# Kernel optimization log

Hardware: AMD Instinct MI355X
Metric: run time of the kernel (lower is better)

Reference implementation:

```python
"""Hybrid diffusion / flow-matching backbone block over latent tokens (2 layers).

Inputs:
  x      (BATCH, SEQ, D_MODEL)      noisy latent tokens, flattened grid (row = t // GRID_W, col = t % GRID_W)
  c      (BATCH, D_MODEL)           per-sample conditioning vector (adaLN)
  ctx    (BATCH, CTX_LEN, D_MODEL)  context tokens (un-noised prefix through the same layers)
  c_ctx  (D_MODEL,)                 learned constant conditioning vector for context tokens
  + per-layer weights
Output:
  (BATCH, SEQ, D_MODEL) latent stream after the final RMSNorm.

Layer 0: Conformer convolution module || multi-scale pooling mixer (one combined input
projection, channel groups concatenated into one output projection), then squared-ReLU MLP.
Layer 1: grouped-query attention with QK RMSNorm and 2-D axial rotary positions, latent queries
attend to all context keys + all latent keys in one softmax (128-query blocks), then MLP.
"""
import jax, jax.numpy as jnp
from jax import lax

D_MODEL = 2048
BATCH = 1
SEQ = 8192
DEPTH = 2

GRID_W = 64
CTX_LEN = 256
N_MOD = 6
EPS = 1e-6
D_CONV = D_MODEL // 2
CONV_WIDTH = 31
D_POOL = D_MODEL // 2
POOL_WINDOWS = (2, 4, 8, 16)
N_POOL_GROUPS = len(POOL_WINDOWS)
POOL_GROUP = D_POOL // N_POOL_GROUPS
D_IN0 = 2 * D_CONV + D_POOL
HEAD_DIM = 128
N_HEADS = D_MODEL // HEAD_DIM
N_KV_HEADS = 4
GROUP = N_HEADS // N_KV_HEADS
D_Q = N_HEADS * HEAD_DIM
D_KV = N_KV_HEADS * HEAD_DIM
Q_BLOCK = 128
ROPE_AXIS = HEAD_DIM // 2
ROPE_THETA = 10000.0
ATTN_SCALE = HEAD_DIM ** -0.5
D_FF = 4 * D_MODEL


def _rmsnorm(x, g=None):
    xf = x.astype(jnp.float32)
    y = (xf * lax.rsqrt(jnp.mean(xf * xf, axis=-1, keepdims=True) + EPS)).astype(x.dtype)
    return y if g is None else y * g


def _layernorm(x, g, b):
    xf = x.astype(jnp.float32)
    mu = jnp.mean(xf, axis=-1, keepdims=True)
    var = jnp.mean(jnp.square(xf - mu), axis=-1, keepdims=True)
    return ((xf - mu) * lax.rsqrt(var + EPS)).astype(x.dtype) * g + b


def _adaln(cond, w, b):
    return jnp.split(jax.nn.silu(cond) @ w + b, N_MOD, axis=-1)


def _modulate(h, shift, scale):
    return h * (1 + scale) + shift


def _conformer_conv(a, gate, conv_w, conv_b, ln_g, ln_b):
    u = a * jax.nn.sigmoid(gate)
    u = lax.conv_general_dilated(
        u, conv_w[:, None, :], window_strides=(1,),
        padding=((CONV_WIDTH // 2, CONV_WIDTH // 2),),
        dimension_numbers=("NWC", "WIO", "NWC"),
        feature_group_count=D_CONV) + conv_b
    return jax.nn.silu(_layernorm(u, ln_g, ln_b))


def _pool_mixer(u, pool_w, pool_scale):
    b, n, _ = u.shape
    uf = u.astype(jnp.float32)
    cs = jnp.concatenate([jnp.zeros((b, 1, D_POOL), jnp.float32), jnp.cumsum(uf, axis=1)], axis=1)
    t = jnp.arange(n)
    means = []
    for g, w in enumerate(POOL_WINDOWS):
        lo = jnp.maximum(t - w // 2, 0)
        hi = jnp.minimum(t - w // 2 + w, n)
        cs_g = cs[..., g * POOL_GROUP:(g + 1) * POOL_GROUP]
        cnt = (hi - lo).astype(jnp.float32)[None, :, None]
        means.append((jnp.take(cs_g, hi, axis=1) - jnp.take(cs_g, lo, axis=1)) / cnt)
    d = (jnp.concatenate(means, axis=-1) - uf).astype(u.dtype)
    d = d.reshape(b, n, N_POOL_GROUPS, POOL_GROUP)
    y = jnp.einsum("bngc,gcd->bngd", d, pool_w).reshape(b, n, D_POOL)
    return y * pool_scale


def _conv_pool_mixer(h, in_w, conv_w, conv_b, ln_g, ln_b, pool_w, pool_scale, out_w):
    a, gate, u = jnp.split(h @ in_w, [D_CONV, 2 * D_CONV], axis=-1)
    y = jnp.concatenate([_conformer_conv(a, gate, conv_w, conv_b, ln_g, ln_b),
                         _pool_mixer(u, pool_w, pool_scale)], axis=-1)
    return y @ out_w


def _rope_axis(xa, pos):
    half = ROPE_AXIS // 2
    freqs = ROPE_THETA ** (-jnp.arange(half, dtype=jnp.float32) / half)
    ang = pos[:, None] * freqs[None, :]
    cos = jnp.cos(ang)[None, :, None, :]
    sin = jnp.sin(ang)[None, :, None, :]
    x1 = xa[..., :half].astype(jnp.float32)
    x2 = xa[..., half:].astype(jnp.float32)
    return jnp.concatenate([x1 * cos - x2 * sin, x1 * sin + x2 * cos], axis=-1).astype(xa.dtype)


def _rope_2d(x, pos_row, pos_col):
    return jnp.concatenate([_rope_axis(x[..., :ROPE_AXIS], pos_row),
                            _rope_axis(x[..., ROPE_AXIS:], pos_col)], axis=-1)


def _gqa_block(qb, k, v):
    s = jnp.einsum("bkgqd,bksd->bkgqs", qb, k, preferred_element_type=jnp.float32) * ATTN_SCALE
    p = jax.nn.softmax(s, axis=-1).astype(v.dtype)
    return jnp.einsum("bkgqs,bksd->bkgqd", p, v)


def _attention_mixer(h, hc, pos_row, pos_col, qkv_w, q_norm_g, k_norm_g, out_w, with_ctx_out):
    b, n, _ = h.shape
    nc = hc.shape[1]
    q, k, v = jnp.split(h @ qkv_w, [D_Q, D_Q + D_KV], axis=-1)
    q = _rope_2d(_rmsnorm(q.reshape(b, n, N_HEADS, HEAD_DIM), q_norm_g), pos_row, pos_col)
    k = _rope_2d(_rmsnorm(k.reshape(b, n, N_KV_HEADS, HEAD_DIM), k_norm_g), pos_row, pos_col)
    v = v.reshape(b, n, N_KV_HEADS, HEAD_DIM)
    if with_ctx_out:
        qc, kc, vc = jnp.split(hc @ qkv_w, [D_Q, D_Q + D_KV], axis=-1)
    else:
        kc, vc = jnp.split(hc @ qkv_w[:, D_Q:], [D_KV], axis=-1)
    kc = _rmsnorm(kc.reshape(b, nc, N_KV_HEADS, HEAD_DIM), k_norm_g)
    vc = vc.reshape(b, nc, N_KV_HEADS, HEAD_DIM)
    k_all = jnp.concatenate([kc, k], axis=1).transpose(0, 2, 1, 3)
    v_all = jnp.concatenate([vc, v], axis=1).transpose(0, 2, 1, 3)
    nb = n // Q_BLOCK
    qb = q.reshape(b, nb, Q_BLOCK, N_KV_HEADS, GROUP, HEAD_DIM).transpose(1, 0, 3, 4, 2, 5)
    o = lax.map(lambda blk: _gqa_block(blk, k_all, v_all), qb)
    o = o.transpose(1, 0, 4, 2, 3, 5).reshape(b, n, D_Q)
    y = o @ out_w
    if with_ctx_out:
        qc = _rmsnorm(qc.reshape(b, nc, N_KV_HEADS, GROUP, HEAD_DIM), q_norm_g).transpose(0, 2, 3, 1, 4)
        oc = _gqa_block(qc, kc.transpose(0, 2, 1, 3), vc.transpose(0, 2, 1, 3))
        yc = oc.transpose(0, 3, 1, 2, 4).reshape(b, nc, D_Q) @ out_w
        return y, yc
    return y, None


def _sqrelu_mlp(h, w1, w2):
    return jnp.square(jax.nn.relu(h @ w1)) @ w2


def setup_inputs(seed: int = 0) -> dict:
    key = jax.random.key(seed)
    ks = jax.random.split(key, 32)

    def nrm(k, shape, s):
        return jax.random.normal(k, shape, jnp.float32) * s

    return {
        "x": nrm(ks[0], (BATCH, SEQ, D_MODEL), 1.0),
        "c": nrm(ks[1], (BATCH, D_MODEL), 1.0),
        "ctx": nrm(ks[2], (BATCH, CTX_LEN, D_MODEL), 1.0),
        "c_ctx": nrm(ks[3], (D_MODEL,), 1.0),
        "l0_ada_w": nrm(ks[4], (D_MODEL, N_MOD * D_MODEL), 0.5 * D_MODEL ** -0.5),
        "l0_ada_b": nrm(ks[5], (N_MOD * D_MODEL,), 0.02),
        "l0_in_w": nrm(ks[6], (D_MODEL, D_IN0), D_MODEL ** -0.5),
        "l0_conv_w": nrm(ks[7], (CONV_WIDTH, D_CONV), CONV_WIDTH ** -0.5),
        "l0_conv_b": nrm(ks[8], (D_CONV,), 0.02),
        "l0_conv_ln_g": 1.0 + nrm(ks[9], (D_CONV,), 0.05),
        "l0_conv_ln_b": nrm(ks[10], (D_CONV,), 0.02),
        "l0_pool_w": nrm(ks[11], (N_POOL_GROUPS, POOL_GROUP, POOL_GROUP), POOL_GROUP ** -0.5),
        "l0_pool_scale": 1.0 + nrm(ks[12], (D_POOL,), 0.1),
        "l0_out_w": nrm(ks[13], (D_CONV + D_POOL, D_MODEL), (D_CONV + D_POOL) ** -0.5),
        "l0_mlp_w1": nrm(ks[14], (D_MODEL, D_FF), D_MODEL ** -0.5),
        "l0_mlp_w2": nrm(ks[15], (D_FF, D_MODEL), D_FF ** -0.5),
        "l1_ada_w": nrm(ks[16], (D_MODEL, N_MOD * D_MODEL), 0.5 * D_MODEL ** -0.5),
        "l1_ada_b": nrm(ks[17], (N_MOD * D_MODEL,), 0.02),
        "l1_qkv_w": nrm(ks[18], (D_MODEL, D_Q + 2 * D_KV), D_MODEL ** -0.5),
        "l1_q_norm_g": 1.0 + nrm(ks[19], (HEAD_DIM,), 0.05),
        "l1_k_norm_g": 1.0 + nrm(ks[20], (HEAD_DIM,), 0.05),
        "l1_out_w": nrm(ks[21], (D_Q, D_MODEL), D_Q ** -0.5),
        "l1_mlp_w1": nrm(ks[22], (D_MODEL, D_FF), D_MODEL ** -0.5),
        "l1_mlp_w2": nrm(ks[23], (D_FF, D_MODEL), D_FF ** -0.5),
        "final_g": 1.0 + nrm(ks[24], (D_MODEL,), 0.05),
    }


def reference(x, c, ctx, c_ctx,
              l0_ada_w, l0_ada_b, l0_in_w, l0_conv_w, l0_conv_b, l0_conv_ln_g, l0_conv_ln_b,
              l0_pool_w, l0_pool_scale, l0_out_w, l0_mlp_w1, l0_mlp_w2,
              l1_ada_w, l1_ada_b, l1_qkv_w, l1_q_norm_g, l1_k_norm_g, l1_out_w,
              l1_mlp_w1, l1_mlp_w2, final_g):
    n = x.shape[1]
    rows = n // GRID_W
    pos_row = jnp.repeat(jnp.arange(rows), GRID_W).astype(jnp.float32)
    pos_col = jnp.tile(jnp.arange(GRID_W), rows).astype(jnp.float32)

    layers = (
        (l0_ada_w, l0_ada_b,
         (l0_in_w, l0_conv_w, l0_conv_b, l0_conv_ln_g, l0_conv_ln_b, l0_pool_w, l0_pool_scale, l0_out_w),
         l0_mlp_w1, l0_mlp_w2),
        (l1_ada_w, l1_ada_b,
         (l1_qkv_w, l1_q_norm_g, l1_k_norm_g, l1_out_w),
         l1_mlp_w1, l1_mlp_w2),
    )

    for i in range(DEPTH):
        ada_w, ada_b, mix_p, w1, w2 = layers[i]
        last = i == DEPTH - 1
        sh1, sc1, g1, sh2, sc2, g2 = [m[:, None, :] for m in _adaln(c, ada_w, ada_b)]
        csh1, csc1, cg1, csh2, csc2, cg2 = _adaln(c_ctx, ada_w, ada_b)
        h = _modulate(_rmsnorm(x), sh1, sc1)
        hc = _modulate(_rmsnorm(ctx), csh1, csc1)
        if i % 2 == 0:
            y = _conv_pool_mixer(h, *mix_p)
            yc = None if last else _conv_pool_mixer(hc, *mix_p)
        else:
            y, yc = _attention_mixer(h, hc, pos_row, pos_col, *mix_p, with_ctx_out=not last)
        x = x + g1 * y
        x = x + g2 * _sqrelu_mlp(_modulate(_rmsnorm(x), sh2, sc2), w1, w2)
        if not last:
            ctx = ctx + cg1 * yc
            ctx = ctx + cg2 * _sqrelu_mlp(_modulate(_rmsnorm(ctx), csh2, csc2), w1, w2)

    return _rmsnorm(x, final_g)
```

## Files before the change

kernel.hip:

```cpp
#include <hip/hip_runtime.h>
#include <hip/hip_cooperative_groups.h>
#include <hip/hip_bf16.h>
#include <cstdio>
#include <cstdint>
namespace cg = cooperative_groups;

#define LAS __attribute__((address_space(3)))
typedef unsigned short bf16_t;
typedef short bf16x8 __attribute__((ext_vector_type(8)));
typedef short s16x4 __attribute__((ext_vector_type(4)));
typedef float f32x4 __attribute__((ext_vector_type(4)));
typedef float f32x2 __attribute__((ext_vector_type(2)));
typedef float f32x16 __attribute__((ext_vector_type(16)));
typedef unsigned u32x4 __attribute__((ext_vector_type(4)));
typedef unsigned u32x2 __attribute__((ext_vector_type(2)));

constexpr int DM = 2048, SEQ = 8192, CTX = 256, MT = SEQ + CTX  , DFF = 8192, DIN = 3072;
constexpr int NMODV = 6 * DM;
constexpr float EPS = 1e-6f;

constexpr size_t MiB = 1u << 20;
constexpr size_t WS_BAR = 65536, WS_CTL_BYTES = 262144;
constexpr size_t WS_MODS = 1 * MiB;
constexpr size_t WS_WIN0 = 2 * MiB, WS_WOUT0 = 14 * MiB, WS_WUP0 = 22 * MiB, WS_WDN0 = 54 * MiB;
// ... 321 lines not shown
  for (int d0 = 0; d0 < 8; ++d0) { int cb = (d0 * 16 + hi * 8) * 2;
    bf16x8 b0 = *reinterpret_cast<const bf16x8*>((const char*)Ks + KSWZ(r32, cb));
    bf16x8 b1 = *reinterpret_cast<const bf16x8*>((const char*)Ks + KSWZ(32 + r32, cb));
    p0 = __builtin_amdgcn_mfma_f32_32x32x16_bf16(b0, qr[d0], p0, 0, 0, 0);
    p1 = __builtin_amdgcn_mfma_f32_32x32x16_bf16(b1, qr[d0], p1, 0, 0, 0); }
}
__device__ __forceinline__ int v_st(int k, int c) { const int kk = (k & ~0xC) | ((k & 4) << 1) | ((k & 8) >> 1); return ((kk >> 3) * 4 + (c >> 5)) * 512 + ((kk & 7) * 32 + (c & 31)) * 2; }
__device__ __forceinline__ int v_rd_base(int lane) { return ((lane & 3) << 3) | (((lane >> 2) & 3) << 6) | (((lane >> 4) & 1) << 5) | (((lane >> 5) & 1) << 8); }
constexpr int v_rd_off(int d0, int ks, int half) { return d0 * 512 + ks * 4096 + half * 2048; }
template <int OFF> __device__ __forceinline__ s16x4 tr_read(int vb) {
  s16x4 r; asm volatile("ds_read_b64_tr_b16 %0, %1 offset:%2" : "=&v"(r) : "v"(vb), "i"(OFF) : "memory"); return r;
}
template <int D0> __device__ __forceinline__ void pv_one(f32x16& od, int vb, bf16x8 pa0, bf16x8 pa1, bf16x8 pa2, bf16x8 pa3) {
  const s16x4 l0 = tr_read<v_rd_off(D0, 0, 0)>(vb), h0 = tr_read<v_rd_off(D0, 0, 1)>(vb), l1 = tr_read<v_rd_off(D0, 1, 0)>(vb), h1 = tr_read<v_rd_off(D0, 1, 1)>(vb);
  const s16x4 l2 = tr_read<v_rd_off(D0, 2, 0)>(vb), h2 = tr_read<v_rd_off(D0, 2, 1)>(vb), l3 = tr_read<v_rd_off(D0, 3, 0)>(vb), h3 = tr_read<v_rd_off(D0, 3, 1)>(vb);
  asm volatile("s_waitcnt lgkmcnt(0)" ::: "memory"); SBAR();
#define PK(L, H) (bf16x8){L[0], L[1], L[2], L[3], H[0], H[1], H[2], H[3]}
  od = __builtin_amdgcn_mfma_f32_32x32x16_bf16(pa0, PK(l0, h0), od, 0, 0, 0);
  od = __builtin_amdgcn_mfma_f32_32x32x16_bf16(pa1, PK(l1, h1), od, 0, 0, 0);
  od = __builtin_amdgcn_mfma_f32_32x32x16_bf16(pa2, PK(l2, h2), od, 0, 0, 0);
  od = __builtin_amdgcn_mfma_f32_32x32x16_bf16(pa3, PK(l3, h3), od, 0, 0, 0);
#undef PK
}
__device__ __forceinline__ void pv_d0(f32x16* o, int vb, bf16x8 pa0, bf16x8 pa1, bf16x8 pa2, bf16x8 pa3) {
  pv_one<0>(o[0], vb, pa0, pa1, pa2, pa3); pv_one<1>(o[1], vb, pa0, pa1, pa2, pa3); pv_one<2>(o[2], vb, pa0, pa1, pa2, pa3); pv_one<3>(o[3], vb, pa0, pa1, pa2, pa3);
}

__device__ __forceinline__ void attn_dense_body(const bf16* __restrict__ Qb, const bf16* __restrict__ Kh, const bf16* __restrict__ Vh,
                                                bf16* __restrict__ Ob, int seq, char* lds, const int tid) {
  const int wid = tid >> 6, lane = tid & 63, r32 = lane & 31, hi = lane >> 5;
  bf16* V_lds = (bf16*)lds; bf16* K_lds = (bf16*)(lds + 2 * SHM_V);
  float* ws = (float*)(lds + 2 * SHM_V + 2 * SHM_K) + wid * 64; float* li_l = ws; float* al_l = ws + 32;
  float m_reg = -1e30f, l_reg = 0; f32x16 o[4] = {}; bf16x8 qr[8];
  const bf16* Qw = Qb + (long)(wid * QBLK + r32) * LDQ + hi * 8;
#pragma unroll
  for (int d0 = 0; d0 < 8; ++d0) qr[d0] = ld8(Qw + d0 * 16);
  const int sr = tid >> 4, sc = (tid & 15) * 8, vst0 = v_st(sr, sc), vst1 = v_st(32 + sr, sc);
  const int vb0 = (int)(uintptr_t)V_lds + v_rd_base(lane);
  struct { bf16x8 vs0, vs1, ks0, ks1; } sr_[2];
#define SLOAD(i, k0) do { sr_[i].vs0 = ld8(&Vh[(long)((k0) + sr) * LDK + sc]); sr_[i].vs1 = ld8(&Vh[(long)((k0) + 32 + sr) * LDK + sc]); \
    sr_[i].ks0 = ld8(&Kh[(long)((k0) + sr) * LDK + sc]); sr_[i].ks1 = ld8(&Kh[(long)((k0) + 32 + sr) * LDK + sc]); } while (0)
#define SWRITE(b, i) do { *(bf16x8*)((char*)V_lds + (b) * SHM_V + vst0) = sr_[i].vs0;          \
    *(bf16x8*)((char*)V_lds + (b) * SHM_V + vst1) = sr_[i].vs1; int kc = sc * 2;               \
    *(bf16x8*)((char*)K_lds + (b) * SHM_K + KSWZ(sr, kc)) = sr_[i].ks0;                       \
    *(bf16x8*)((char*)K_lds + (b) * SHM_K + KSWZ(32 + sr, kc)) = sr_[i].ks1; } while (0)
#define SWAIT() asm volatile("s_waitcnt vmcnt(4)" ::: "memory")
#define RESC(a) do { if (__any((a) < 1.f)) { if (hi == 0) al_l[r32] = (a); asm volatile("s_waitcnt lgkmcnt(0)" ::: "memory"); \
    for (int d = 0; d < 4; ++d) for (int r = 0; r < 16; ++r) o[d][r] *= al_l[crow(r, hi)]; } } while (0)
  f32x16 pA0, pA1, pB0, pB1; float mnA, mnB, alA, alB; bf16x8 pa0, pa1, pa2, pa3; const int NT = seq / KVBLK;
  constexpr int SE = 0, SO = 1;
  SLOAD(SE, 0); asm volatile("s_waitcnt vmcnt(0)" ::: "memory"); SWRITE(0, SE); __syncthreads();
  qkt(pA0, pA1, K_lds, qr, r32, hi); partialSM(pA0, pA1, m_reg, mnA, alA);
  SLOAD(SO, KVBLK); if (2 < NT) SLOAD(SE, 2 * KVBLK);
  SWAIT(); SWRITE(1, SO); __syncthreads();
  for (int j = 1; j + 1 < NT; j += 2) {
    SBAR(); qkt(pB0, pB1, (bf16*)((char*)K_lds + SHM_K), qr, r32, hi);
    finishSM(pA0, pA1, alA, l_reg, pa0, pa1, pa2, pa3); SBAR();
    SLOAD(SO, (j + 2) * KVBLK); SBAR();
    pv_d0(o, vb0, pa0, pa1, pa2, pa3); partialSM(pB0, pB1, m_reg, mnB, alB);
    __syncthreads(); SWAIT(); SWRITE(0, SE);
    RESC(alB); __syncthreads();
    SBAR(); qkt(pA0, pA1, K_lds, qr, r32, hi);
    finishSM(pB0, pB1, alB, l_reg, pa0, pa1, pa2, pa3); SBAR();
    if (j + 3 < NT) SLOAD(SE, (j + 3) * KVBLK); SBAR();
    pv_d0(o, vb0 + (int)SHM_V, pa0, pa1, pa2, pa3); partialSM(pA0, pA1, m_reg, mnA, alA);
    __syncthreads(); SWAIT(); SWRITE(1, SO);
    RESC(alA); __syncthreads();
  }
  SBAR(); qkt(pB0, pB1, (bf16*)((char*)K_lds + SHM_K), qr, r32, hi);
  finishSM(pA0, pA1, alA, l_reg, pa0, pa1, pa2, pa3); SBAR();
  pv_d0(o, vb0, pa0, pa1, pa2, pa3); partialSM(pB0, pB1, m_reg, mnB, alB);
  __syncthreads(); RESC(alB);
  finishSM(pB0, pB1, alB, l_reg, pa0, pa1, pa2, pa3); SBAR();
  pv_d0(o, vb0 + (int)SHM_V, pa0, pa1, pa2, pa3);
  if (hi == 0) li_l[r32] = l_reg; asm volatile("s_waitcnt lgkmcnt(0)" ::: "memory");
  float rli[16];
#pragma unroll
  for (int r = 0; r < 16; ++r) rli[r] = __builtin_amdgcn_rcpf(li_l[crow(r, hi)]);
  bf16* Ow = Ob + (long)(wid * QBLK) * LDO;
#pragma unroll
  for (int r = 0; r < 16; ++r) { int orow = crow(r, hi);
    for (int d0 = 0; d0 < 4; ++d0) Ow[(long)orow * LDO + d0 * 32 + r32] = __float2bfloat16(o[d0][r] * rli[r]); }
  __syncthreads();
#undef SLOAD
#undef SWRITE
#undef SWAIT
#undef RESC
}
#undef KSWZ
#undef SBAR
}

#define XB_TMO      128
#define XB_XCNT(j)  (256  + 64 * (j))
#define XB_XSUB(j)  (1280 + 64 * (j))
#define XB_XGEN(j)  (2304 + 64 * (j))
#define XB_TOP      3328
#define XB_TOPGEN   3392
#define XCD_BAR_WORDS 3456
#define XB_SPIN_CAP (1u << 18)
__device__ __forceinline__ unsigned xb_ld(unsigned* p)              { return __hip_atomic_load(p, __ATOMIC_RELAXED, __HIP_MEMORY_SCOPE_AGENT); }
__device__ __forceinline__ unsigned xb_add(unsigned* p, unsigned v) { return __hip_atomic_fetch_add(p, v, __ATOMIC_RELAXED, __HIP_MEMORY_SCOPE_AGENT); }
__device__ __forceinline__ unsigned xb_xcc_id() { return (unsigned)__builtin_amdgcn_s_getreg((3 << 11) | 20) & 0xFu; }
#define XB_SPIN(cond, bar) do { unsigned _sp = 0; while (cond) { __builtin_amdgcn_s_sleep(1); \
    if ((++_sp & 255u) == 0u) { if (xb_ld(&(bar)[XB_TMO])) break; if (_sp > XB_SPIN_CAP) { atomicAdd(&(bar)[XB_TMO], 1u); break; } } } } while (0)
struct XcdBarrier { unsigned* bar; unsigned x; volatile LAS unsigned* st; };
__device__ __forceinline__ XcdBarrier xcd_barrier_post(unsigned* bar, volatile LAS unsigned* st) {
    XcdBarrier b; b.bar = bar; b.x = xb_xcc_id(); b.st = st;
    if (threadIdx.x == 0) (void)xb_add(&bar[XB_XCNT(b.x)], 1u);
    return b;
}
__device__ __forceinline__ void xcd_barrier_complete(unsigned* bar, unsigned x, unsigned& nloc, unsigned& nx) {
    const unsigned G = gridDim.x * gridDim.y * gridDim.z;
    unsigned sum, cnt, mine, sp = 0u;
    for (;;) {
        sum = 0u; cnt = 0u; mine = 0u;
#pragma unroll
        for (unsigned j = 0; j < 16; ++j) { const unsigned c = xb_ld(&bar[XB_XCNT(j)]); sum += c; cnt += (c > 0u) ? 1u : 0u; mine = (j == x) ? c : mine; }
        if (sum == G) break;
        __builtin_amdgcn_s_sleep(1);
        if ((++sp & 255u) == 0u) { if (xb_ld(&bar[XB_TMO])) break; if (sp > XB_SPIN_CAP) { atomicAdd(&bar[XB_TMO], 1u); break; } }
    }
    nloc = mine > 0u ? mine : 1u; nx = cnt > 0u ? cnt : 1u;
}
__device__ __forceinline__ void xcd_barrier(const XcdBarrier& b) {
    asm volatile("s_waitcnt vmcnt(0)" ::: "memory");
    __syncthreads();
    if (threadIdx.x == 0) {
        unsigned* bar = b.bar;
        __builtin_amdgcn_s_waitcnt(0);
        unsigned nloc = b.st[0], nx = b.st[1];
        if (nloc == 0u) { xcd_barrier_complete(bar, b.x, nloc, nx); b.st[0] = nloc; b.st[1] = nx; }
        const unsigned old = xb_add(&bar[XB_XSUB(b.x)], 1u);
        const unsigned gen = old / nloc;
        if (old + 1u == (gen + 1u) * nloc) {
            __builtin_amdgcn_fence(__ATOMIC_RELEASE, "agent");
            asm volatile("s_waitcnt vmcnt(0)" ::: "memory");
            const unsigned og = xb_add(&bar[XB_TOP], 1u);
            const unsigned tg = og / nx;
            if (og + 1u == (tg + 1u) * nx) xb_add(&bar[XB_TOPGEN], 1u);
            else XB_SPIN(xb_ld(&bar[XB_TOPGEN]) == tg, bar);
            __builtin_amdgcn_fence(__ATOMIC_ACQUIRE, "agent");
            xb_add(&bar[XB_XGEN(b.x)], 1u);
            asm volatile("s_waitcnt vmcnt(0)" ::: "memory");
        } else {
            XB_SPIN(xb_ld(&bar[XB_XGEN(b.x)]) == gen, bar);
            __builtin_amdgcn_fence(__ATOMIC_ACQUIRE, "agent");
            asm volatile("s_waitcnt vmcnt(0)" ::: "memory");
        }
    }
    __syncthreads();
}

__device__ __forceinline__ void transpose_item(const float* W, int K, int N, bf16_t* WT, int glu_perm, LAS float* scr, int item, int lane, const float* colscale = nullptr) {
    const int nblk = N / 32, kb = item / nblk, nb = item % nblk, k0 = 64 * kb, n0 = 32 * nb;
    int r0 = n0;
    if (glu_perm && n0 < 2048) { const int half = n0 >> 10, ch = n0 & 1023; r0 = (ch >> 7) * 256 + half * 128 + (ch & 127); }
    const int lr = lane >> 3, c4 = (lane & 7) * 4;
    f32x4 v[8];
#pragma unroll
    for (int i = 0; i < 8; ++i) v[i] = *(const f32x4*)(W + (size_t)(k0 + lr + 8 * i) * N + n0 + c4);
    const f32x4 csc = colscale ? *(const f32x4*)(colscale + n0 + c4) : (f32x4){1.f, 1.f, 1.f, 1.f};
#pragma unroll
    for (int i = 0; i < 8; ++i) { LAS float* d = scr + (lr + 8 * i) * 33 + c4; const f32x4 w = v[i] * csc; d[0] = w.x; d[1] = w.y; d[2] = w.z; d[3] = w.w; }
    asm volatile("s_waitcnt lgkmcnt(0)" ::: "memory");
    const int c = lane & 7;
#pragma unroll
    for (int j = 0; j < 4; ++j) { const int n = (lane >> 3) + 8 * j; const LAS float* sp = scr + (8 * c) * 33 + n;
        u32x4 o; o.x = cvt_pk_bf16(sp[0 * 33], sp[1 * 33]); o.y = cvt_pk_bf16(sp[2 * 33], sp[3 * 33]); o.z = cvt_pk_bf16(sp[4 * 33], sp[5 * 33]); o.w = cvt_pk_bf16(sp[6 * 33], sp[7 * 33]);
        *(u32x4*)(WT + (size_t)(r0 + n) * K + k0 + 8 * c) = o; }
    asm volatile("s_waitcnt lgkmcnt(0)" ::: "memory");
}

__device__ __forceinline__ void norm_finish(const f32x4 (&v)[8], const float* sh, const float* sc, bf16_t* orow, int lane) {
    float s = 0.f;
#pragma unroll
    for (int j = 0; j < 8; ++j) s += (v[j].x * v[j].x + v[j].y * v[j].y) + (v[j].z * v[j].z + v[j].w * v[j].w);
    const float rstd = 1.0f / sqrtf(wave_sum(s) * (1.f / DM) + EPS);
    u32x2* o8 = (u32x2*)orow + lane;
#pragma unroll
    for (int j = 0; j < 8; ++j) { const f32x4 a = ((const f32x4*)sc)[lane + 64 * j], b = ((const f32x4*)sh)[lane + 64 * j]; const f32x4 y = v[j] * rstd * (a + 1.0f) + b;
        u32x2 w; w.x = cvt_pk_bf16(y.x, y.y); w.y = cvt_pk_bf16(y.z, y.w); o8[64 * j] = w; }
}
__device__ __forceinline__ void norm_mod_row(const float* xrow, const float* sh, const float* sc, bf16_t* orow, int lane) {
    const f32x4* xr = (const f32x4*)xrow + lane; f32x4 v[8];
#pragma unroll
    for (int j = 0; j < 8; ++j) v[j] = xr[64 * j];
    norm_finish(v, sh, sc, orow, lane);
}
__device__ __forceinline__ void norm_mod_row_parts(const float* base, const float* gate, const float* part, int S, float* xout, const float* sh, const float* sc, bf16_t* orow, int lane) {
    f32x4 v[8], a[8];
#pragma unroll
    for (int j = 0; j < 8; ++j) { v[j] = ((const f32x4*)base)[lane + 64 * j]; a[j] = (f32x4){0.f, 0.f, 0.f, 0.f}; }
    for (int sl = 0; sl < S; ++sl) { const f32x4* pp = (const f32x4*)(part + (size_t)sl * 256 * DM) + lane;
#pragma unroll
        for (int j = 0; j < 8; ++j) a[j] += pp[64 * j]; }
#pragma unroll
    for (int j = 0; j < 8; ++j) { v[j] += ((const f32x4*)gate)[lane + 64 * j] * a[j]; ((f32x4*)xout)[lane + 64 * j] = v[j]; }
    norm_finish(v, sh, sc, orow, lane);
}

template <int W> __device__ __forceinline__ void pool_chunk(const float* U, bf16_t* Dd, int row0, int seq_lo, int seq_hi, int ch) {
    f32x2 in[W + 7];
#pragma unroll
    for (int i = 0; i < W + 7; ++i) { const int r = row0 - W / 2 + i; const bool ok = (r >= seq_lo) && (r < seq_hi);
        in[i] = ok ? *(const f32x2*)(U + (size_t)r * 1024 + ch) : (f32x2){0.f, 0.f}; }
#pragma unroll
    for (int o = 0; o < 8; ++o) { f32x2 s = {0.f, 0.f};
#pragma unroll
        for (int j = 0; j < W; ++j) s += in[o + j];
        const int t = row0 + o; const int lo = max(t - W / 2, seq_lo), hi = min(t - W / 2 + W, seq_hi); const float inv = 1.0f / (float)(hi - lo);
        const f32x2 d = s * inv - in[o + W / 2];
        *(unsigned*)(Dd + (size_t)t * 1024 + ch) = cvt_pk_bf16(d.x, d.y); }
}

struct Params { const float* in[25]; float* out; unsigned char* ws; };

__global__ void __launch_bounds__(512, 2) fwd_mega(Params p) {
    extern __shared__ __attribute__((aligned(16))) unsigned char lds_raw[];
    cg::grid_group grid = cg::this_grid();
    LAS unsigned char* lds = (LAS unsigned char*)lds_raw;
    const int G = gridDim.x, bx = blockIdx.x;
#define PHASE_BEGIN() int tid = threadIdx.x; asm volatile("" : "+v"(tid)); size_t wz_ = 0; asm volatile("" : "+s"(wz_)); unsigned char* ws = p.ws + wz_; \
    const int lane = tid & 63, wave = __builtin_amdgcn_readfirstlane(tid >> 6); const int gw = bx * 8 + wave, NGW = G * 8; (void)lane; (void)gw; (void)NGW; \
    float* MODS = (float*)(ws + WS_MODS); (void)MODS
#define DEFP(T, name, off) T* name = (T*)(ws + (off))
    volatile LAS unsigned* MISC = (volatile LAS unsigned*)(lds + 131072 + 320);
    if (threadIdx.x < 32) MISC[threadIdx.x] = 0u;
    __syncthreads();
    const XcdBarrier xbar = xcd_barrier_post((unsigned*)(p.ws + WS_BAR), MISC + 8);
#define GRID_BAR() xcd_barrier(xbar)
#define MOD(l, cnd, chunk) (MODS + ((l) * 2 + (cnd)) * NMODV + (chunk) * DM)

    {
        PHASE_BEGIN();
        LAS float* sS = (LAS float*)lds;
        LAS float* red = (LAS float*)(lds + 16384);
        for (int k = tid; k < DM; k += 512) { const float a = p.in[1][k], b = p.in[3][k]; sS[k] = a / (1.0f + expf(-a)); sS[DM + k] = b / (1.0f + expf(-b)); }
        __syncthreads();
        const int cgi = tid & 7, ks = tid >> 3;
        for (int item = bx; item < 768; item += G) {
            const int l = item / 384, col0 = (item % 384) * 32;
            const float* Wa = l ? p.in[16] : p.in[4]; const float* bvec = l ? p.in[17] : p.in[5];
            f32x4 a0 = {0.f, 0.f, 0.f, 0.f}, a1 = {0.f, 0.f, 0.f, 0.f};
            const float* wp = Wa + (size_t)(ks * 32) * NMODV + col0 + cgi * 4;
#pragma unroll 8
            for (int kk = 0; kk < 32; ++kk) { const f32x4 w = *(const f32x4*)(wp + (size_t)kk * NMODV); const float s0 = sS[ks * 32 + kk], s1 = sS[DM + ks * 32 + kk]; a0 += w * s0; a1 += w * s1; }
            *(LAS f32x4*)(red + (ks * 8 + cgi) * 8) = a0; *(LAS f32x4*)(red + (ks * 8 + cgi) * 8 + 4) = a1;
            __syncthreads();
            if (tid < 64) { float s = 0.f;
#pragma unroll 8
                for (int q = 0; q < 64; ++q) s += red[q * 64 + tid];
                const int cnd = (tid >> 2) & 1, colj = (tid >> 3) * 4 + (tid & 3);
                MODS[(l * 2 + cnd) * NMODV + col0 + colj] = s + bvec[col0 + colj]; }
            __syncthreads();
        }
        __syncthreads();
        LAS float* scr = (LAS float*)(lds + wave * 16384);
        constexpr int I_IN = 32 * 96, I_OUT = 32 * 64, I_UP = 32 * 256, I_DN = 128 * 64, I_PW = 4 * 8;
        constexpr int NITEMS = 2 * (I_IN + I_OUT + I_UP + I_DN) + 4 * I_PW;
        for (int it = gw; it < NITEMS; it += NGW) {
            int r = it;
            if (r < I_IN) { transpose_item(p.in[6], DM, DIN, (bf16_t*)(ws + WS_WIN0), 1, scr, r, lane); continue; } r -= I_IN;
            if (r < I_OUT) { transpose_item(p.in[13], DM, DM, (bf16_t*)(ws + WS_WOUT0), 0, scr, r, lane); continue; } r -= I_OUT;
            if (r < I_UP) { transpose_item(p.in[14], DM, DFF, (bf16_t*)(ws + WS_WUP0), 0, scr, r, lane); continue; } r -= I_UP;
            if (r < I_DN) { transpose_item(p.in[15], DFF, DM, (bf16_t*)(ws + WS_WDN0), 0, scr, r, lane); continue; } r -= I_DN;
            if (r < I_IN) { transpose_item(p.in[18], DM, DIN, (bf16_t*)(ws + WS_WQKV1), 0, scr, r, lane); continue; } r -= I_IN;
            if (r < I_OUT) { transpose_item(p.in[21], DM, DM, (bf16_t*)(ws + WS_WOUT1), 0, scr, r, lane); continue; } r -= I_OUT;
            if (r < I_UP) { transpose_item(p.in[22], DM, DFF, (bf16_t*)(ws + WS_WUP1), 0, scr, r, lane); continue; } r -= I_UP;
            if (r < I_DN) { transpose_item(p.in[23], DFF, DM, (bf16_t*)(ws + WS_WDN1), 0, scr, r, lane); continue; } r -= I_DN;
            { const int gidx = r / I_PW; transpose_item(p.in[11] + (size_t)gidx * 65536, 256, 256, (bf16_t*)(ws + WS_WPOOL) + (size_t)gidx * 65536, 0, scr, r % I_PW, lane, p.in[12] + gidx * 256); }
        }
    }
    grid.sync();

    {
        PHASE_BEGIN(); DEFP(bf16_t, XN, WS_XN);
        for (int row = gw; row < MT; row += NGW) {
            const bool isc = row >= SEQ;
            norm_mod_row(isc ? p.in[2] + (size_t)(row - SEQ) * DM : p.in[0] + (size_t)row * DM, MOD(0, isc ? 1 : 0, 0), MOD(0, isc ? 1 : 0, 1), XN + (size_t)row * DM, lane);
        }
    }
    GRID_BAR();

    {
        PHASE_BEGIN(); DEFP(bf16_t, XN, WS_XN); DEFP(bf16_t, W_IN0, WS_WIN0); DEFP(float, GLU, WS_GLU); DEFP(float, U, WS_U);
        pg8::Gemm g{XN, W_IN0, MT, DIN, DM, DM, DM, 0}; pg8::StaticOrder S; S.init(MT, DIN, DM, G, bx);
        pg8::EpiGlu E{GLU, U};
        pg8::gemm_phase<pg8::EpiGlu, pg8::StaticOrder, true, true>(lds, g, S, E, tid);
    }
    GRID_BAR();

    {
        PHASE_BEGIN(); DEFP(float, GLU, WS_GLU); DEFP(float, U, WS_U); DEFP(bf16_t, YC, WS_YC); DEFP(bf16_t, Dd, WS_D);
        const int ch = 2 * tid;
        f32x2 cw[31];
#pragma unroll
        for (int j = 0; j < 31; ++j) cw[j] = *(const f32x2*)(p.in[7] + j * 1024 + ch);
        const f32x2 cb = *(const f32x2*)(p.in[8] + ch), lg = *(const f32x2*)(p.in[9] + ch), lb = *(const f32x2*)(p.in[10] + ch);
        LAS float* red1 = (LAS float*)lds; LAS float* red2 = (LAS float*)(lds + 256);
        for (int chunk = bx; chunk < MT / 8; chunk += G) {
            const int row0 = chunk * 8; const int seq_lo = row0 < SEQ ? 0 : SEQ, seq_hi = row0 < SEQ ? SEQ : MT;
            f32x2 acc[8];
#pragma unroll
            for (int o = 0; o < 8; ++o) acc[o] = cb;
#pragma unroll
            for (int i = 0; i < 38; ++i) { const int r = row0 - 15 + i; const bool ok = (r >= seq_lo) && (r < seq_hi);
                const f32x2 xv = ok ? *(const f32x2*)(GLU + (size_t)r * 1024 + ch) : (f32x2){0.f, 0.f};
#pragma unroll
                for (int o = 0; o < 8; ++o) { const int j = i - o; if (j >= 0 && j < 31) acc[o] += xv * cw[j]; } }
            float s[8];
#pragma unroll
            for (int o = 0; o < 8; ++o) s[o] = wave_sum(acc[o].x + acc[o].y);
            if (lane == 0) {
#pragma unroll
                for (int o = 0; o < 8; ++o) red1[wave * 8 + o] = s[o]; }
            __syncthreads();
#pragma unroll
            for (int o = 0; o < 8; ++o) { float t = 0.f;
#pragma unroll
                for (int w = 0; w < 8; ++w) t += red1[w * 8 + o];
                const float mean = t * (1.f / 1024.f); acc[o] = acc[o] - mean; s[o] = wave_sum(acc[o].x * acc[o].x + acc[o].y * acc[o].y); }
            if (lane == 0) {
#pragma unroll
                for (int o = 0; o < 8; ++o) red2[wave * 8 + o] = s[o]; }
            __syncthreads();
#pragma unroll
            for (int o = 0; o < 8; ++o) { float t = 0.f;
#pragma unroll
                for (int w = 0; w < 8; ++w) t += red2[w * 8 + o];
                const float rstd = 1.0f / sqrtf(t * (1.f / 1024.f) + EPS);
                const f32x2 y = acc[o] * rstd * lg + lb;
                const float y0 = y.x * sigmoidf_(y.x), y1 = y.y * sigmoidf_(y.y);
                *(unsigned*)(YC + (size_t)(row0 + o) * DM + ch) = cvt_pk_bf16(y0, y1); }
            const int pg = wave >> 1;
            if (pg == 0) pool_chunk<2>(U, Dd, row0, seq_lo, seq_hi, ch);
            else if (pg == 1) pool_chunk<4>(U, Dd, row0, seq_lo, seq_hi, ch);
            else if (pg == 2) pool_chunk<8>(U, Dd, row0, seq_lo, seq_hi, ch);
            else pool_chunk<16>(U, Dd, row0, seq_lo, seq_hi, ch);
        }
    }
    GRID_BAR();

    {
        PHASE_BEGIN(); DEFP(bf16_t, Dd, WS_D); DEFP(bf16_t, W_POOL, WS_WPOOL); DEFP(bf16_t, YC, WS_YC);
        pg8::Gemm g{Dd, W_POOL, MT, 1024, 256, 1024, 256, 256}; pg8::StaticOrder S; S.init(MT, 1024, 256, G, bx);
        pg8::EpiBf16<0, false> E{YC, DM, 1024, nullptr};
        pg8::gemm_phase<pg8::EpiBf16<0, false>, pg8::StaticOrder, true, true>(lds, g, S, E, tid);
    }
    GRID_BAR();

    {
        PHASE_BEGIN(); DEFP(bf16_t, YC, WS_YC); DEFP(bf16_t, W_OUT0, WS_WOUT0); DEFP(float, XR, WS_XR); DEFP(float, PART, WS_PART);
        pg8::Gemm g{YC, W_OUT0, MT, DM, DM, DM, DM, 0}; pg8::SplitOrder S; S.init(SEQ, DM, DM, G, bx, 32, S_OUT0);
        pg8::EpiRes E{p.in[0], p.in[2], MOD(0, 0, 2), MOD(0, 1, 2), XR, PART};
        pg8::gemm_phase<pg8::EpiRes, pg8::SplitOrder, true, true>(lds, g, S, E, tid);
    }
    GRID_BAR();

    {
        PHASE_BEGIN(); DEFP(bf16_t, XN, WS_XN); DEFP(float, XR, WS_XR); DEFP(float, PART, WS_PART);
        for (int r = gw; r < MT; r += NGW) {
            if (r < CTX) { const int row = SEQ + r;
                norm_mod_row_parts(p.in[2] + (size_t)r * DM, MOD(0, 1, 2), PART + (size_t)r * DM, S_OUT0, XR + (size_t)row * DM, MOD(0, 1, 3), MOD(0, 1, 4), XN + (size_t)row * DM, lane);
            } else { const int row = r - CTX; norm_mod_row(XR + (size_t)row * DM, MOD(0, 0, 3), MOD(0, 0, 4), XN + (size_t)row * DM, lane); }
        }
    }
    GRID_BAR();

    {
        PHASE_BEGIN(); DEFP(bf16_t, XN, WS_XN); DEFP(bf16_t, W_UP0, WS_WUP0); DEFP(bf16_t, H, WS_R);
        pg8::Gemm g{XN, W_UP0, MT, DFF, DM, DM, DM, 0}; pg8::StaticOrder S; S.init(MT, DFF, DM, G, bx);
        pg8::EpiBf16<1, false> E{H, DFF, 0, nullptr};
        pg8::gemm_phase<pg8::EpiBf16<1, false>, pg8::StaticOrder, true, true>(lds, g, S, E, tid);
    }
    GRID_BAR();

    {
        PHASE_BEGIN(); DEFP(bf16_t, H, WS_R); DEFP(bf16_t, W_DN0, WS_WDN0); DEFP(float, XR, WS_XR); DEFP(float, PART, WS_PART);
        pg8::Gemm g{H, W_DN0, MT, DM, DFF, DFF, DFF, 0}; pg8::SplitOrder S; S.init(SEQ, DM, DFF, G, bx, 32, S_DN0);
        pg8::EpiRes E{XR, XR + (size_t)SEQ * DM, MOD(0, 0, 5), MOD(0, 1, 5), XR, PART};
        pg8::gemm_phase<pg8::EpiRes, pg8::SplitOrder, true, true>(lds, g, S, E, tid);
    }
    GRID_BAR();

    {
        PHASE_BEGIN(); DEFP(bf16_t, XN, WS_XN); DEFP(float, XR, WS_XR); DEFP(float, PART, WS_PART);
        for (int r = gw; r < MT; r += NGW) {
            if (r < CTX) { const int row = SEQ + r;
                norm_mod_row_parts(XR + (size_t)row * DM, MOD(0, 1, 5), PART + (size_t)r * DM, S_DN0, XR + (size_t)row * DM, MOD(1, 1, 0), MOD(1, 1, 1), XN + (size_t)row * DM, lane);
            } else { const int row = r - CTX; norm_mod_row(XR + (size_t)row * DM, MOD(1, 0, 0), MOD(1, 0, 1), XN + (size_t)row * DM, lane); }
        }
    }
    GRID_BAR();

    {
        PHASE_BEGIN(); DEFP(bf16_t, XN, WS_XN); DEFP(bf16_t, W_QKV1, WS_WQKV1); DEFP(float, QKVRAW, WS_QKVRAW);
        pg8::Gemm g{XN, W_QKV1, MT, DIN, DM, DM, DM, 0}; pg8::StaticOrder S; S.init(MT, DIN, DM, G, bx);
        pg8::EpiF32 E{QKVRAW, DIN};
        pg8::gemm_phase<pg8::EpiF32, pg8::StaticOrder, true, true>(lds, g, S, E, tid);
    }
    GRID_BAR();

    {
        PHASE_BEGIN(); DEFP(float, QKVRAW, WS_QKVRAW); DEFP(bf16_t, Qb, WS_Q); DEFP(bf16_t, Kb, WS_K); DEFP(bf16_t, Vb, WS_V);
        const int l31 = lane & 31, hsel = lane >> 5, d0 = 4 * l31, axis = l31 >> 4; const bool second = (l31 & 8) != 0;
        float freq[4];
#pragma unroll
        for (int c = 0; c < 4; ++c) freq[c] = exp2f(-(float)(((d0 & 31) + c)) * (13.287712379549449f / 32.0f));
        const f32x4 qg = *(const f32x4*)(p.in[19] + d0), kg = *(const f32x4*)(p.in[20] + d0);
        for (int row = gw; row < MT; row += NGW) {
            const bool isc = row >= SEQ; const f32x4* src = (const f32x4*)(QKVRAW + (size_t)row * DIN) + lane;
            f32x4 v[12];
#pragma unroll
            for (int j = 0; j < 12; ++j) v[j] = src[64 * j];
            f32x4 cs = {1.f, 1.f, 1.f, 1.f}, sn = {0.f, 0.f, 0.f, 0.f};
            if (!isc) { const float pos = (float)(axis == 0 ? (row >> 6) : (row & 63));
#pragma unroll
                for (int c = 0; c < 4; ++c) { const float ang = pos * freq[c]; cs[c] = cosf(ang); sn[c] = sinf(ang); } }
            const int krow = isc ? row - SEQ : CTX + row;
#pragma unroll
            for (int j = 0; j < 10; ++j) {
                if (j < 8 && isc) continue;
                float ss = (v[j].x * v[j].x + v[j].y * v[j].y) + (v[j].z * v[j].z + v[j].w * v[j].w);
#pragma unroll
                for (int o = 1; o < 32; o <<= 1) ss += __shfl_xor(ss, o);
                const float rstd = 1.0f / sqrtf(ss * (1.f / 128.f) + EPS);
                const f32x4 y = v[j] * rstd * (j < 8 ? qg : kg);
                f32x4 pr; pr.x = __shfl_xor(y.x, 8); pr.y = __shfl_xor(y.y, 8); pr.z = __shfl_xor(y.z, 8); pr.w = __shfl_xor(y.w, 8);
                const f32x4 o4 = second ? (pr * sn + y * cs) : (y * cs - pr * sn);
                u32x2 w; w.x = cvt_pk_bf16(o4.x, o4.y); w.y = cvt_pk_bf16(o4.z, o4.w);
                if (j < 8) *(u32x2*)(Qb + (size_t)row * DM + (2 * j + hsel) * 128 + d0) = w;
                else *(u32x2*)(Kb + (size_t)krow * 512 + (2 * (j - 8) + hsel) * 128 + d0) = w;
            }
#pragma unroll
            for (int j = 10; j < 12; ++j) { u32x2 w; w.x = cvt_pk_bf16(v[j].x, v[j].y); w.y = cvt_pk_bf16(v[j].z, v[j].w);
                *(u32x2*)(Vb + (size_t)krow * 512 + (2 * (j - 10) + hsel) * 128 + d0) = w; }
        }
    }
    GRID_BAR();

    {
        PHASE_BEGIN(); DEFP(bf16_t, Qb, WS_Q); DEFP(bf16_t, Kb, WS_K); DEFP(bf16_t, Vb, WS_V); DEFP(bf16_t, Ob, WS_O);
        const int vcu = (G % 8 == 0) ? (bx % 8) * (G / 8) + bx / 8 : bx;
        for (int uidx = vcu; uidx < 16 * 32; uidx += G) {
            const int h = uidx >> 5, qb = uidx & 31, kvh = h >> 2;
            att::attn_dense_body((const att::bf16*)Qb + (size_t)qb * 256 * DM + h * 128, (const att::bf16*)Kb + kvh * 128, (const att::bf16*)Vb + kvh * 128,
                                 (att::bf16*)Ob + (size_t)qb * 256 * DM + h * 128, MT, (char*)lds_raw, tid);
        }
    }
    GRID_BAR();

    {
        PHASE_BEGIN(); DEFP(bf16_t, Ob, WS_O); DEFP(bf16_t, W_OUT1, WS_WOUT1); DEFP(float, XR, WS_XR);
        pg8::Gemm g{Ob, W_OUT1, SEQ, DM, DM, DM, DM, 0}; pg8::StaticOrder S; S.init(SEQ, DM, DM, G, bx);
        pg8::EpiRes E{XR, XR, MOD(1, 0, 2), MOD(1, 0, 2), XR, nullptr};
        pg8::gemm_phase<pg8::EpiRes, pg8::StaticOrder, true, true>(lds, g, S, E, tid);
    }
    GRID_BAR();

    {
        PHASE_BEGIN(); DEFP(bf16_t, XN, WS_XN); DEFP(float, XR, WS_XR);
        for (int row = gw; row < SEQ; row += NGW) norm_mod_row(XR + (size_t)row * DM, MOD(1, 0, 3), MOD(1, 0, 4), XN + (size_t)row * DM, lane);
    }
    GRID_BAR();

    {
        PHASE_BEGIN(); DEFP(bf16_t, XN, WS_XN); DEFP(bf16_t, W_UP1, WS_WUP1); DEFP(bf16_t, H, WS_R);
        pg8::Gemm g{XN, W_UP1, SEQ, DFF, DM, DM, DM, 0}; pg8::StaticOrder S; S.init(SEQ, DFF, DM, G, bx);
        pg8::EpiBf16<1, false> E{H, DFF, 0, nullptr};
        pg8::gemm_phase<pg8::EpiBf16<1, false>, pg8::StaticOrder, true, true>(lds, g, S, E, tid);
    }
    GRID_BAR();

    {
        PHASE_BEGIN(); DEFP(bf16_t, H, WS_R); DEFP(bf16_t, W_DN1, WS_WDN1); DEFP(float, XR, WS_XR);
        pg8::Gemm g{H, W_DN1, SEQ, DM, DFF, DFF, DFF, 0}; pg8::StaticOrder S; S.init(SEQ, DM, DFF, G, bx);
        pg8::EpiRes E{XR, XR, MOD(1, 0, 5), MOD(1, 0, 5), XR, nullptr};
        pg8::gemm_phase<pg8::EpiRes, pg8::StaticOrder, true, true>(lds, g, S, E, tid);
    }
    GRID_BAR();

    {
        PHASE_BEGIN(); DEFP(float, XR, WS_XR);
        for (int row = gw; row < SEQ; row += NGW) {
            const f32x4* xr = (const f32x4*)(XR + (size_t)row * DM) + lane; f32x4 v[8]; float s = 0.f;
#pragma unroll
            for (int j = 0; j < 8; ++j) { v[j] = xr[64 * j]; s += (v[j].x * v[j].x + v[j].y * v[j].y) + (v[j].z * v[j].z + v[j].w * v[j].w); }
            const float rstd = 1.0f / sqrtf(wave_sum(s) * (1.f / DM) + EPS);
            f32x4* o = (f32x4*)(p.out + (size_t)row * DM) + lane;
#pragma unroll
            for (int j = 0; j < 8; ++j) o[64 * j] = v[j] * rstd * ((const f32x4*)p.in[24])[lane + 64 * j];
        }
    }
#undef MOD
#undef GRID_BAR
}

extern "C" void kernel_launch(void* const* d_in, const int* in_sizes, int n_in, void* d_out, int out_size, void* d_ws, size_t ws_size, hipStream_t stream) {
    static int grid = 0;
    if (grid == 0) {
        if (n_in != 25 || ws_size < WS_END) { fprintf(stderr, "kernel_launch: n_in %d ws %zu (need 25, >= %zu)\n", n_in, ws_size, (size_t)WS_END); }
        int dev = 0, cus = 0, per_cu = 0;
        hipGetDevice(&dev);
        hipDeviceGetAttribute(&cus, hipDeviceAttributeMultiprocessorCount, dev);
        hipFuncSetAttribute((const void*)fwd_mega, hipFuncAttributeMaxDynamicSharedMemorySize, LDS_BYTES);
        hipOccupancyMaxActiveBlocksPerMultiprocessor(&per_cu, (const void*)fwd_mega, 512, LDS_BYTES);
        (void)hipGetLastError();
        if (per_cu < 1) { fprintf(stderr, "kernel_launch: occupancy query says %d blocks per CU\n", per_cu); per_cu = 1; }
        grid = cus;
    }
    (void)hipMemsetAsync(d_ws, 0, WS_CTL_BYTES, stream);
    Params p{};
    for (int i = 0; i < 25; ++i) p.in[i] = (const float*)d_in[i];
    p.out = (float*)d_out; p.ws = (unsigned char*)d_ws;
    void* args[] = {&p};
    hipError_t e = hipLaunchCooperativeKernel((const void*)fwd_mega, dim3(grid), dim3(512), args, LDS_BYTES, stream);
    if (e != hipSuccess) fprintf(stderr, "cooperative launch failed: %s (grid %d)\n", hipGetErrorString(e), grid);
}
```

Measured before the change: 2.380 ms.

## Defer weight conversions and layer-1 adaLN into idle blocks of later GEMM phases

The upfront phase that transposed and converted every fp32 weight matrix to bf16 now converts only the weights needed by the first GEMM. The remaining conversions, and the layer-1 adaLN projection, move into later GEMM phases. They run on the blocks left without a tile in the last wave (bx >= nwg % G), each just before that weight is first used. The conversion loop also software-pipelines its global loads, prefetching the next item before storing the current one. This hides conversion work in tail idle time, at the cost of relying on tail imbalance and possibly lengthening phases if the idle blocks are too few for the deferred work.

```diff
diff --git a/kernel.hip b/kernel.hip
--- a/kernel.hip
+++ b/kernel.hip
@@ -497,24 +497,70 @@
     __syncthreads();
 }
 
-__device__ __forceinline__ void transpose_item(const float* W, int K, int N, bf16_t* WT, int glu_perm, LAS float* scr, int item, int lane, const float* colscale = nullptr) {
-    const int nblk = N / 32, kb = item / nblk, nb = item % nblk, k0 = 64 * kb, n0 = 32 * nb;
+struct Params { const float* in[25]; float* out; unsigned char* ws; };
+
+constexpr int CI_IN = 32 * 96, CI_OUT = 32 * 64, CI_UP = 32 * 256, CI_DN = 128 * 64, CI_PW = 32;
+constexpr int CV_IN0 = 0, CV_POOL = CV_IN0 + CI_IN, CV_OUT0 = CV_POOL + 4 * CI_PW, CV_UP0 = CV_OUT0 + CI_OUT, CV_DN0 = CV_UP0 + CI_UP,
+              CV_QKV1 = CV_DN0 + CI_DN, CV_OUT1 = CV_QKV1 + CI_IN, CV_UP1 = CV_OUT1 + CI_OUT, CV_DN1 = CV_UP1 + CI_UP, CV_END = CV_DN1 + CI_DN;
+struct CvtMat { const float* W; bf16_t* WT; const float* cs; int K, N, glu; };
+__device__ __forceinline__ void cvt_load(const CvtMat& d, int item, int lane, f32x4 (&v)[8]) {
+    const int nblk = d.N / 32, kb = item / nblk, nb = item % nblk, k0 = 64 * kb, n0 = 32 * nb, lr = lane >> 3, c4 = (lane & 7) * 4;
+#pragma unroll
+    for (int i = 0; i < 8; ++i) v[i] = *(const f32x4*)(d.W + (size_t)(k0 + lr + 8 * i) * d.N + n0 + c4);
+}
+__device__ __forceinline__ void cvt_to_lds(const CvtMat& d, int item, int lane, const f32x4 (&v)[8], LAS float* scr) {
+    const int nblk = d.N / 32, nb = item % nblk, n0 = 32 * nb, lr = lane >> 3, c4 = (lane & 7) * 4;
+    const f32x4 csc = d.cs ? *(const f32x4*)(d.cs + n0 + c4) : (f32x4){1.f, 1.f, 1.f, 1.f};
+#pragma unroll
+    for (int i = 0; i < 8; ++i) { LAS float* q = scr + (lr + 8 * i) * 33 + c4; const f32x4 w = v[i] * csc; q[0] = w.x; q[1] = w.y; q[2] = w.z; q[3] = w.w; }
+}
+__device__ __forceinline__ void cvt_store(const CvtMat& d, int item, int lane, const LAS float* scr) {
+    const int nblk = d.N / 32, kb = item / nblk, nb = item % nblk, k0 = 64 * kb, n0 = 32 * nb;
     int r0 = n0;
-    if (glu_perm && n0 < 2048) { const int half = n0 >> 10, ch = n0 & 1023; r0 = (ch >> 7) * 256 + half * 128 + (ch & 127); }
-    const int lr = lane >> 3, c4 = (lane & 7) * 4;
-    f32x4 v[8];
-#pragma unroll
-    for (int i = 0; i < 8; ++i) v[i] = *(const f32x4*)(W + (size_t)(k0 + lr + 8 * i) * N + n0 + c4);
-    const f32x4 csc = colscale ? *(const f32x4*)(colscale + n0 + c4) : (f32x4){1.f, 1.f, 1.f, 1.f};
-#pragma unroll
-    for (int i = 0; i < 8; ++i) { LAS float* d = scr + (lr + 8 * i) * 33 + c4; const f32x4 w = v[i] * csc; d[0] = w.x; d[1] = w.y; d[2] = w.z; d[3] = w.w; }
-    asm volatile("s_waitcnt lgkmcnt(0)" ::: "memory");
+    if (d.glu && n0 < 2048) { const int half = n0 >> 10, ch = n0 & 1023; r0 = (ch >> 7) * 256 + half * 128 + (ch & 127); }
     const int c = lane & 7;
 #pragma unroll
     for (int j = 0; j < 4; ++j) { const int n = (lane >> 3) + 8 * j; const LAS float* sp = scr + (8 * c) * 33 + n;
         u32x4 o; o.x = cvt_pk_bf16(sp[0 * 33], sp[1 * 33]); o.y = cvt_pk_bf16(sp[2 * 33], sp[3 * 33]); o.z = cvt_pk_bf16(sp[4 * 33], sp[5 * 33]); o.w = cvt_pk_bf16(sp[6 * 33], sp[7 * 33]);
-        *(u32x4*)(WT + (size_t)(r0 + n) * K + k0 + 8 * c) = o; }
-    asm volatile("s_waitcnt lgkmcnt(0)" ::: "memory");
+        *(u32x4*)(d.WT + (size_t)(r0 + n) * d.K + k0 + 8 * c) = o; }
+}
+__device__ __forceinline__ void cvt_matrix(const CvtMat& d, int nitems, int off, int widx, int wstride, LAS float* scr, int lane) {
+    int it = (widx + wstride - (off % wstride)) % wstride; if (it >= nitems) return;
+    f32x4 v[8]; cvt_load(d, it, lane, v);
+    for (;;) {
+        cvt_to_lds(d, it, lane, v, scr);
+        const int nx = it + wstride; const bool more = nx < nitems;
+        if (more) cvt_load(d, nx, lane, v);
+        asm volatile("s_waitcnt lgkmcnt(0)" ::: "memory");
+        cvt_store(d, it, lane, scr);
+        asm volatile("s_waitcnt lgkmcnt(0)" ::: "memory");
+        if (!more) break;
+        it = nx;
+    }
+}
+__device__ __forceinline__ void adaln_items(const Params& p, float* MODS, LAS unsigned char* lds, int l, int bidx, int bstride, int tid) {
+    LAS float* sS = (LAS float*)lds;
+    LAS float* red = (LAS float*)(lds + 16384);
+    __syncthreads();
+    for (int k = tid; k < DM; k += 512) { const float a = p.in[1][k], b = p.in[3][k]; sS[k] = a / (1.0f + expf(-a)); sS[DM + k] = b / (1.0f + expf(-b)); }
+    __syncthreads();
+    const int cgi = tid & 7, ks = tid >> 3;
+    const float* Wa = l ? p.in[16] : p.in[4]; const float* bvec = l ? p.in[17] : p.in[5];
+    for (int item = bidx; item < 384; item += bstride) {
+        const int col0 = item * 32;
+        f32x4 a0 = {0.f, 0.f, 0.f, 0.f}, a1 = {0.f, 0.f, 0.f, 0.f};
+        const float* wp = Wa + (size_t)(ks * 32) * NMODV + col0 + cgi * 4;
+#pragma unroll 8
+        for (int kk = 0; kk < 32; ++kk) { const f32x4 w = *(const f32x4*)(wp + (size_t)kk * NMODV); const float s0 = sS[ks * 32 + kk], s1 = sS[DM + ks * 32 + kk]; a0 += w * s0; a1 += w * s1; }
+        *(LAS f32x4*)(red + (ks * 8 + cgi) * 8) = a0; *(LAS f32x4*)(red + (ks * 8 + cgi) * 8 + 4) = a1;
+        __syncthreads();
+        if (tid < 64) { float sm = 0.f;
+#pragma unroll 8
+            for (int q = 0; q < 64; ++q) sm += red[q * 64 + tid];
+            const int cnd = (tid >> 2) & 1, colj = (tid >> 3) * 4 + (tid & 3);
+            MODS[(l * 2 + cnd) * NMODV + col0 + colj] = sm + bvec[col0 + colj]; }
+        __syncthreads();
+    }
 }
 
 __device__ __forceinline__ void norm_finish(const f32x4 (&v)[8], const float* sh, const float* sc, bf16_t* orow, int lane) {
@@ -558,8 +604,6 @@
         const f32x2 d = s * inv - in[o + W / 2];
         *(unsigned*)(Dd + (size_t)t * 1024 + ch) = cvt_pk_bf16(d.x, d.y); }
 }
-
-struct Params { const float* in[25]; float* out; unsigned char* ws; };
 
 __global__ void __launch_bounds__(512, 2) fwd_mega(Params p) {
     extern __shared__ __attribute__((aligned(16))) unsigned char lds_raw[];
@@ -579,43 +623,10 @@
 
     {
         PHASE_BEGIN();
-        LAS float* sS = (LAS float*)lds;
-        LAS float* red = (LAS float*)(lds + 16384);
-        for (int k = tid; k < DM; k += 512) { const float a = p.in[1][k], b = p.in[3][k]; sS[k] = a / (1.0f + expf(-a)); sS[DM + k] = b / (1.0f + expf(-b)); }
-        __syncthreads();
-        const int cgi = tid & 7, ks = tid >> 3;
-        for (int item = bx; item < 768; item += G) {
-            const int l = item / 384, col0 = (item % 384) * 32;
-            const float* Wa = l ? p.in[16] : p.in[4]; const float* bvec = l ? p.in[17] : p.in[5];
-            f32x4 a0 = {0.f, 0.f, 0.f, 0.f}, a1 = {0.f, 0.f, 0.f, 0.f};
-            const float* wp = Wa + (size_t)(ks * 32) * NMODV + col0 + cgi * 4;
-#pragma unroll 8
-            for (int kk = 0; kk < 32; ++kk) { const f32x4 w = *(const f32x4*)(wp + (size_t)kk * NMODV); const float s0 = sS[ks * 32 + kk], s1 = sS[DM + ks * 32 + kk]; a0 += w * s0; a1 += w * s1; }
-            *(LAS f32x4*)(red + (ks * 8 + cgi) * 8) = a0; *(LAS f32x4*)(red + (ks * 8 + cgi) * 8 + 4) = a1;
-            __syncthreads();
-            if (tid < 64) { float s = 0.f;
-#pragma unroll 8
-                for (int q = 0; q < 64; ++q) s += red[q * 64 + tid];
-                const int cnd = (tid >> 2) & 1, colj = (tid >> 3) * 4 + (tid & 3);
-                MODS[(l * 2 + cnd) * NMODV + col0 + colj] = s + bvec[col0 + colj]; }
-            __syncthreads();
-        }
-        __syncthreads();
+        adaln_items(p, MODS, lds, 0, bx, G, tid);
         LAS float* scr = (LAS float*)(lds + wave * 16384);
-        constexpr int I_IN = 32 * 96, I_OUT = 32 * 64, I_UP = 32 * 256, I_DN = 128 * 64, I_PW = 4 * 8;
-        constexpr int NITEMS = 2 * (I_IN + I_OUT + I_UP + I_DN) + 4 * I_PW;
-        for (int it = gw; it < NITEMS; it += NGW) {
-            int r = it;
-            if (r < I_IN) { transpose_item(p.in[6], DM, DIN, (bf16_t*)(ws + WS_WIN0), 1, scr, r, lane); continue; } r -= I_IN;
-            if (r < I_OUT) { transpose_item(p.in[13], DM, DM, (bf16_t*)(ws + WS_WOUT0), 0, scr, r, lane); continue; } r -= I_OUT;
-            if (r < I_UP) { transpose_item(p.in[14], DM, DFF, (bf16_t*)(ws + WS_WUP0), 0, scr, r, lane); continue; } r -= I_UP;
-            if (r < I_DN) { transpose_item(p.in[15], DFF, DM, (bf16_t*)(ws + WS_WDN0), 0, scr, r, lane); continue; } r -= I_DN;
-            if (r < I_IN) { transpose_item(p.in[18], DM, DIN, (bf16_t*)(ws + WS_WQKV1), 0, scr, r, lane); continue; } r -= I_IN;
-            if (r < I_OUT) { transpose_item(p.in[21], DM, DM, (bf16_t*)(ws + WS_WOUT1), 0, scr, r, lane); continue; } r -= I_OUT;
-            if (r < I_UP) { transpose_item(p.in[22], DM, DFF, (bf16_t*)(ws + WS_WUP1), 0, scr, r, lane); continue; } r -= I_UP;
-            if (r < I_DN) { transpose_item(p.in[23], DFF, DM, (bf16_t*)(ws + WS_WDN1), 0, scr, r, lane); continue; } r -= I_DN;
-            { const int gidx = r / I_PW; transpose_item(p.in[11] + (size_t)gidx * 65536, 256, 256, (bf16_t*)(ws + WS_WPOOL) + (size_t)gidx * 65536, 0, scr, r % I_PW, lane, p.in[12] + gidx * 256); }
-        }
+        cvt_matrix(CvtMat{p.in[6], (bf16_t*)(ws + WS_WIN0), nullptr, DM, DIN, 1}, CI_IN, 0, gw, NGW, scr, lane);
+        for (int g4 = 0; g4 < 4; ++g4) cvt_matrix(CvtMat{p.in[11] + (size_t)g4 * 65536, (bf16_t*)(ws + WS_WPOOL) + (size_t)g4 * 65536, p.in[12] + g4 * 256, 256, 256, 0}, CI_PW, CI_IN + g4 * CI_PW, gw, NGW, scr, lane);
     }
     grid.sync();
 
@@ -633,6 +644,9 @@
         pg8::Gemm g{XN, W_IN0, MT, DIN, DM, DM, DM, 0}; pg8::StaticOrder S; S.init(MT, DIN, DM, G, bx);
         pg8::EpiGlu E{GLU, U};
         pg8::gemm_phase<pg8::EpiGlu, pg8::StaticOrder, true, true>(lds, g, S, E, tid);
+        { const int first = S.nwg % G; if (bx >= first) { __syncthreads(); LAS float* scr = (LAS float*)(lds + wave * 16384); const int widx = (bx - first) * 8 + wave, wstr = (G - first) * 8;
+            cvt_matrix(CvtMat{p.in[13], (bf16_t*)(ws + WS_WOUT0), nullptr, DM, DM, 0}, CI_OUT, 0, widx, wstr, scr, lane);
+            cvt_matrix(CvtMat{p.in[14], (bf16_t*)(ws + WS_WUP0), nullptr, DM, DFF, 0}, CI_UP, CI_OUT, widx, wstr, scr, lane); } }
     }
     GRID_BAR();
 
@@ -718,6 +732,11 @@
         pg8::Gemm g{XN, W_UP0, MT, DFF, DM, DM, DM, 0}; pg8::StaticOrder S; S.init(MT, DFF, DM, G, bx);
         pg8::EpiBf16<1, false> E{H, DFF, 0, nullptr};
         pg8::gemm_phase<pg8::EpiBf16<1, false>, pg8::StaticOrder, true, true>(lds, g, S, E, tid);
+        { const int first = S.nwg % G; if (bx >= first) { adaln_items(p, MODS, lds, 1, bx - first, G - first, tid); __syncthreads();
+            LAS float* scr = (LAS float*)(lds + wave * 16384); const int widx = (bx - first) * 8 + wave, wstr = (G - first) * 8;
+            cvt_matrix(CvtMat{p.in[15], (bf16_t*)(ws + WS_WDN0), nullptr, DFF, DM, 0}, CI_DN, 0, widx, wstr, scr, lane);
+            cvt_matrix(CvtMat{p.in[18], (bf16_t*)(ws + WS_WQKV1), nullptr, DM, DIN, 0}, CI_IN, CI_DN, widx, wstr, scr, lane);
+            cvt_matrix(CvtMat{p.in[21], (bf16_t*)(ws + WS_WOUT1), nullptr, DM, DM, 0}, CI_OUT, CI_DN + CI_IN, widx, wstr, scr, lane); } }
     }
     GRID_BAR();
 
@@ -744,6 +763,9 @@
         pg8::Gemm g{XN, W_QKV1, MT, DIN, DM, DM, DM, 0}; pg8::StaticOrder S; S.init(MT, DIN, DM, G, bx);
         pg8::EpiF32 E{QKVRAW, DIN};
         pg8::gemm_phase<pg8::EpiF32, pg8::StaticOrder, true, true>(lds, g, S, E, tid);
+        { const int first = S.nwg % G; if (bx >= first) { __syncthreads(); LAS float* scr = (LAS float*)(lds + wave * 16384); const int widx = (bx - first) * 8 + wave, wstr = (G - first) * 8;
+            cvt_matrix(CvtMat{p.in[22], (bf16_t*)(ws + WS_WUP1), nullptr, DM, DFF, 0}, CI_UP, 0, widx, wstr, scr, lane);
+            cvt_matrix(CvtMat{p.in[23], (bf16_t*)(ws + WS_WDN1), nullptr, DFF, DM, 0}, CI_DN, CI_UP, widx, wstr, scr, lane); } }
     }
     GRID_BAR();
 
```

Result: faster. 2.329 ms (-2.1%).
